# Kernel tuning notes

Measured on AMD Instinct MI355X. Metric: run time of the kernel, lower is better.

Reference implementation:

```python
"""Hybrid streaming-encoder trunk: DEPTH sandwich-normed residual layers.

Even layers: one combined input projection whose columns are split between
  (A) a short gated convolution mixer  y_A = B * dwconv3(C * h_A)  (causal, width 3)
  (B) gated linear attention (GLA) with a low-rank data-dependent forget gate,
      computed chunkwise (CHUNK frames) with a forward recurrence over chunks.
  Outputs of A and B are concatenated and sent through one output projection.
Odd layers: (C) Conformer convolution module (pointwise+GLU -> causal depthwise
  conv width 31 -> LayerNorm -> swish -> pointwise).
Every layer: dense squared-ReLU MLP (hidden 4*D_MODEL).
Every sub-layer: x <- x + RMSNorm_post(f(RMSNorm_pre(x))).

Input  x: (BATCH, SEQ, D_MODEL) float32
Output   : (BATCH, SEQ, D_MODEL)
"""
import jax, jax.numpy as jnp
from jax import lax

D_MODEL = 1024
BATCH = 1
SEQ = 16384
DEPTH = 4

CHUNK = 64
SC_WIDTH = D_MODEL // 2
SC_KERNEL = 3
GLA_HEADS = 4
GLA_DK = D_MODEL // 2 // GLA_HEADS
GLA_DV = D_MODEL // GLA_HEADS
GLA_RANK = 16
GLA_GATE_NORM = 16.0
CF_KERNEL = 31
MLP_HIDDEN = 4 * D_MODEL
EPS = 1e-6

GLA_KEY = GLA_HEADS * GLA_DK
GLA_VAL = GLA_HEADS * GLA_DV
AB_SPLIT = (SC_WIDTH, SC_WIDTH, SC_WIDTH, GLA_KEY, GLA_KEY, GLA_VAL, GLA_VAL, GLA_RANK)
AB_IN = sum(AB_SPLIT)
AB_MIX = SC_WIDTH + GLA_VAL


def rms_norm(x, g):
    xf = x.astype(jnp.float32)
    y = xf * lax.rsqrt(jnp.mean(jnp.square(xf), axis=-1, keepdims=True) + EPS)
    return (y * g.astype(jnp.float32)).astype(x.dtype)


def layer_norm(x, g, b):
    xf = x.astype(jnp.float32)
    mu = jnp.mean(xf, axis=-1, keepdims=True)
    xc = xf - mu
    y = xc * lax.rsqrt(jnp.mean(jnp.square(xc), axis=-1, keepdims=True) + EPS)
    return (y * g.astype(jnp.float32) + b.astype(jnp.float32)).astype(x.dtype)


def causal_depthwise_conv(x, w):
    K, C = w.shape
    return lax.conv_general_dilated(
        x, w[:, None, :].astype(x.dtype), window_strides=(1,), padding=[(K - 1, 0)],
        dimension_numbers=('NWC', 'WIO', 'NWC'), feature_group_count=C)


def split_cols(z, sizes):
    idx, acc = [], 0
    for s in sizes[:-1]:
        acc += s
        idx.append(acc)
    return jnp.split(z, idx, axis=-1)


def gla_chunked(q, k, v, gk, g_out, norm_g):
    """Gated linear attention. q,k,gk: (B,T,GLA_KEY); v,g_out: (B,T,GLA_VAL).
    S_t = diag(alpha_t) S_{t-1} + k_t^T v_t ; o_t = q_t S_t, computed per chunk."""
    B, T, _ = q.shape
    N = T // CHUNK
    out_dtype = v.dtype

    def heads(t, d):
        return t.reshape(B, N, CHUNK, GLA_HEADS, d).transpose(1, 0, 3, 2, 4).astype(jnp.float32)

    qh = heads(q, GLA_DK) * (GLA_DK ** -0.5)
    kh = heads(k, GLA_DK)
    vh = heads(v, GLA_DV)
    gh = heads(jax.nn.log_sigmoid(gk.astype(jnp.float32)) / GLA_GATE_NORM, GLA_DK)
    causal = jnp.tril(jnp.ones((CHUNK, CHUNK), dtype=bool))[None, None, :, :, None]

    def body(S, inp):
        qc, kc, vc, gc = inp
        b = jnp.cumsum(gc, axis=2)
        b_last = b[:, :, -1, :]
        o_inter = jnp.einsum('bhik,bhkv->bhiv', qc * jnp.exp(b), S)
        diff = b[:, :, :, None, :] - b[:, :, None, :, :]
        decay = jnp.where(causal, jnp.exp(jnp.minimum(diff, 0.0)), 0.0)
        attn = jnp.einsum('bhik,bhijk,bhjk->bhij', qc, decay, kc)
        o = o_inter + jnp.einsum('bhij,bhjv->bhiv', attn, vc)
        S_new = S * jnp.exp(b_last)[..., None] + jnp.einsum(
            'bhjk,bhjv->bhkv', kc * jnp.exp(b_last[:, :, None, :] - b), vc)
        return S_new, o

    S0 = jnp.zeros((B, GLA_HEADS, GLA_DK, GLA_DV), jnp.float32)
    _, o = lax.scan(body, S0, (qh, kh, vh, gh))
    o = o.transpose(1, 0, 3, 2, 4).reshape(B, T, GLA_HEADS, GLA_DV)
    o = rms_norm(o, norm_g) * jax.nn.silu(g_out.astype(jnp.float32).reshape(B, T, GLA_HEADS, GLA_DV))
    return o.reshape(B, T, GLA_VAL).astype(out_dtype)


def shortconv_gla_mixer(h, w_in, w_gk2, b_gk2, w_sc, gla_norm_g, w_out):
    z = h @ w_in
    sc_x, sc_b, sc_c, q, k, v, g_out, gk_lr = split_cols(z, AB_SPLIT)
    y_a = sc_b * causal_depthwise_conv(sc_c * sc_x, w_sc)
    gk = gk_lr @ w_gk2 + b_gk2
    y_b = gla_chunked(q, k, v, gk, g_out, gla_norm_g)
    return jnp.concatenate([y_a, y_b], axis=-1) @ w_out


def conformer_conv(h, w_pw1, b_pw1, w_dw, b_dw, ln_g, ln_b, w_pw2, b_pw2):
    u = h @ w_pw1 + b_pw1
    u1, u2 = jnp.split(u, 2, axis=-1)
    u = u1 * jax.nn.sigmoid(u2)
    d = causal_depthwise_conv(u, w_dw) + b_dw
    d = jax.nn.silu(layer_norm(d, ln_g, ln_b))
    return d @ w_pw2 + b_pw2


def setup_inputs(seed: int = 0) -> dict:
    key = jax.random.key(seed)
    ks = iter(jax.random.split(key, 32))
    ne = (DEPTH + 1) // 2
    no = DEPTH // 2
    D = D_MODEL

    def nrm(shape, scale):
        return jax.random.normal(next(ks), shape, jnp.float32) * scale

    def gain(shape):
        return 1.0 + nrm(shape, 0.02)

    return {
        "x": nrm((BATCH, SEQ, D), 1.0),
        "norm_mix_pre": gain((DEPTH, D)),
        "norm_mix_post": gain((DEPTH, D)),
        "norm_mlp_pre": gain((DEPTH, D)),
        "norm_mlp_post": gain((DEPTH, D)),
        "ab_w_in": nrm((ne, D, AB_IN), D ** -0.5),
        "gla_w_gk2": nrm((ne, GLA_RANK, GLA_KEY), GLA_RANK ** -0.5),
        "gla_b_gk2": nrm((ne, GLA_KEY), 0.01),
        "sc_w_conv": nrm((ne, SC_KERNEL, SC_WIDTH), SC_KERNEL ** -0.5),
        "gla_norm_g": gain((ne, GLA_DV)),
        "ab_w_out": nrm((ne, AB_MIX, D), AB_MIX ** -0.5),
        "cf_w_pw1": nrm((no, D, 2 * D), D ** -0.5),
        "cf_b_pw1": nrm((no, 2 * D), 0.01),
        "cf_w_dw": nrm((no, CF_KERNEL, D), CF_KERNEL ** -0.5),
        "cf_b_dw": nrm((no, D), 0.01),
        "cf_ln_g": gain((no, D)),
        "cf_ln_b": nrm((no, D), 0.01),
        "cf_w_pw2": nrm((no, D, D), D ** -0.5),
        "cf_b_pw2": nrm((no, D), 0.01),
        "mlp_w1": nrm((DEPTH, D, MLP_HIDDEN), D ** -0.5),
        "mlp_w2": nrm((DEPTH, MLP_HIDDEN, D), MLP_HIDDEN ** -0.5),
    }


def reference(x, norm_mix_pre, norm_mix_post, norm_mlp_pre, norm_mlp_post,
              ab_w_in, gla_w_gk2, gla_b_gk2, sc_w_conv, gla_norm_g, ab_w_out,
              cf_w_pw1, cf_b_pw1, cf_w_dw, cf_b_dw, cf_ln_g, cf_ln_b, cf_w_pw2, cf_b_pw2,
              mlp_w1, mlp_w2):
    for layer in range(DEPTH):
        i = layer // 2
        h = rms_norm(x, norm_mix_pre[layer])
        if layer % 2 == 0:
            y = shortconv_gla_mixer(h, ab_w_in[i], gla_w_gk2[i], gla_b_gk2[i],
                                    sc_w_conv[i], gla_norm_g[i], ab_w_out[i])
        else:
            y = conformer_conv(h, cf_w_pw1[i], cf_b_pw1[i], cf_w_dw[i], cf_b_dw[i],
                               cf_ln_g[i], cf_ln_b[i], cf_w_pw2[i], cf_b_pw2[i])
        x = x + rms_norm(y, norm_mix_post[layer])
        h = rms_norm(x, norm_mlp_pre[layer])
        y = jnp.square(jax.nn.relu(h @ mlp_w1[layer])) @ mlp_w2[layer]
        x = x + rms_norm(y, norm_mlp_post[layer])
    return x
```

## Files before the change

### kernel.hip

```cpp
#include <hip/hip_runtime.h>
#include <cstdio>
#include <cstdint>
namespace pg8 {
#define PG8_LAS __attribute__((address_space(3)))
typedef unsigned short bf16_t;
typedef short bf16x8 __attribute__((ext_vector_type(8)));
typedef float f32x4 __attribute__((ext_vector_type(4)));
typedef unsigned u32x4 __attribute__((ext_vector_type(4)));
constexpr int BM = 256, BK = 64, HALF = 128, HTB = HALF * BK * 2  , STAGE_BYTES = 8 * HTB, NXCD = 8, WGM = 8;

__host__ __device__ __forceinline__ int lds_byte(int r, int c) { const int st = (r >> 4) * 2 + (c >> 5), rr = r & 15, cc = c & 31, ob = rr * 64 + cc * 2; return st * 1024 + (ob ^ (((ob >> 9) & 1) << 5)); }
__host__ __device__ __forceinline__ void stage_rc(int b, int& R, int& C) { const int st = b / 1024, sb = b % 1024, swz = sb ^ (((sb >> 9) & 1) << 5); R = (st >> 1) * 16 + swz / 64; C = (st & 1) * 32 + (swz % 64) / 2; }
__host__ __device__ __forceinline__ int perm32(int rho) { const int n = rho >> 4, i = rho & 15; return 8 * (i >> 2) + 4 * n + (i & 3); }

struct Unit { int pm, pn; };
struct Gemm { const bf16_t* A; const bf16_t* Bt; int M, N, K; };

struct StaticOrder {
    int nM, nN, nwg, G, c;
    __host__ __device__ void init(int M, int N, int G_, int c_) { nM = M / BM; nN = N / BM; nwg = nM * nN; G = G_; c = c_; }
    __host__ __device__ bool next(int i, Unit& u) const {
        const long L = (long)i * G + c; if (L >= nwg) return false;
        int wgid = (int)L; { const int q = nwg / NXCD, r = nwg % NXCD, xcd = wgid % NXCD, off = wgid / NXCD; wgid = (xcd < r ? xcd * (q + 1) : r * (q + 1) + (xcd - r) * q) + off; }
        const int nig = WGM * nN, gid = wgid / nig, fm = gid * WGM, gsz = (nM - fm) < WGM ? (nM - fm) : WGM;
// ... 36 lines not shown
    __device__ __forceinline__ void operator()(const f32x4 (&acc)[2][2][4][2], const Unit& u, int wr, int wc, int fr, int fq) const {
        const int row0 = u.pm * BM + wr * 64 + fr, col0 = u.pn * BM + wc * 32 + 4 * fq;
        f32x4 bv[2][2];
#pragma unroll
        for (int bj = 0; bj < 2; ++bj)
#pragma unroll
            for (int n = 0; n < 2; ++n) bv[bj][n] = HAS_BIAS ? *(const f32x4*)(bias + col0 + bj * HALF + n * 16) : (f32x4){0.f, 0.f, 0.f, 0.f};
#pragma unroll
        for (int ai = 0; ai < 2; ++ai)
#pragma unroll
            for (int m = 0; m < 4; ++m) { float* rowp = C + (size_t)(row0 + ai * HALF + m * 16) * ldc + col0;
#pragma unroll
                for (int bj = 0; bj < 2; ++bj)
#pragma unroll
                    for (int n = 0; n < 2; ++n) *(f32x4*)(rowp + bj * HALF + n * 16) = acc[ai][bj][m][n] + bv[bj][n]; }
    }
};
struct EpiRelu2 {
    static constexpr bool PERM = true, AFTER_DRAIN = false;
    bf16_t* O; int ldc;
    __device__ __forceinline__ void operator()(const f32x4 (&acc)[2][2][4][2], const Unit& u, int wr, int wc, int fr, int fq) const {
        const int row0 = u.pm * BM + wr * 64 + fr, col0 = u.pn * BM + wc * 32 + 8 * fq;
#pragma unroll
        for (int ai = 0; ai < 2; ++ai)
#pragma unroll
            for (int m = 0; m < 4; ++m) { bf16_t* rowp = O + (size_t)(row0 + ai * HALF + m * 16) * ldc + col0;
#pragma unroll
                for (int bj = 0; bj < 2; ++bj) { f32x4 v0 = acc[ai][bj][m][0], v1 = acc[ai][bj][m][1];
#pragma unroll
                    for (int j = 0; j < 4; ++j) { const float a = fmaxf(v0[j], 0.f), b = fmaxf(v1[j], 0.f); v0[j] = a * a; v1[j] = b * b; }
                    u32x4 w; w.x = cvt_pk_bf16(v0[0], v0[1]); w.y = cvt_pk_bf16(v0[2], v0[3]); w.z = cvt_pk_bf16(v1[0], v1[1]); w.w = cvt_pk_bf16(v1[2], v1[3]);
                    *(u32x4*)(rowp + bj * HALF) = w; } }
    }
};
struct EpiGLU {
    static constexpr bool PERM = true, AFTER_DRAIN = false;
    bf16_t* U; const float* bias;
    __device__ __forceinline__ void operator()(const f32x4 (&acc)[2][2][4][2], const Unit& u, int wr, int wc, int fr, int fq) const {
        const int row0 = u.pm * BM + wr * 64 + fr, col0 = u.pn * HALF + wc * 32 + 8 * fq;
        f32x4 b1[2], b2[2];
#pragma unroll
        for (int n = 0; n < 2; ++n) { b1[n] = *(const f32x4*)(bias + col0 + 4 * n); b2[n] = *(const f32x4*)(bias + 1024 + col0 + 4 * n); }
#pragma unroll
        for (int ai = 0; ai < 2; ++ai)
#pragma unroll
            for (int m = 0; m < 4; ++m) { bf16_t* rowp = U + (size_t)(row0 + ai * HALF + m * 16) * 1024 + col0;
                f32x4 o[2];
#pragma unroll
                for (int n = 0; n < 2; ++n) { const f32x4 a = acc[ai][0][m][n] + b1[n], g = acc[ai][1][m][n] + b2[n];
#pragma unroll
                    for (int j = 0; j < 4; ++j) o[n][j] = a[j] * __builtin_amdgcn_rcpf(1.f + __expf(-g[j])); }
                u32x4 w; w.x = cvt_pk_bf16(o[0][0], o[0][1]); w.y = cvt_pk_bf16(o[0][2], o[0][3]); w.z = cvt_pk_bf16(o[1][0], o[1][1]); w.w = cvt_pk_bf16(o[1][2], o[1][3]);
                *(u32x4*)rowp = w; }
    }
};
}
namespace pg8 {
template <class Epi, class Sched, bool ALIGN_EPI = false, bool SP2 = false>
__device__ __forceinline__ void gemm_phase(PG8_LAS unsigned char* lds, const Gemm g, const Sched& S, const Epi& E) {
    int tid = threadIdx.x; asm volatile("" : "+v"(tid)); const int wid = __builtin_amdgcn_readfirstlane(tid >> 6), lane = tid & 63, wr = wid >> 2, wc = wid & 3, fr = lane & 15, fq = lane >> 4;
    const int K = g.K, nt = K / BK;
    unsigned voffA[2], voffB[2];
#pragma unroll
    for (int i = 0; i < 2; ++i) { int R, C; stage_rc(tid * 16 + i * 8192, R, C); const int Rb = Epi::PERM ? ((R & ~31) + perm32(R & 31)) : R;
        voffA[i] = (unsigned)(R * K + C) * 2u; voffB[i] = (unsigned)(Rb * K + C) * 2u; }
    const size_t kstep = (size_t)(BK * 2);
    const size_t hstep = (size_t)HALF * K * 2;
    const size_t tstep = 2 * hstep;
    const unsigned ldsw = (unsigned)wid * 1024u;
    const int aoff = lds_byte(wr * 64 + fr, fq * 8), boff = lds_byte(wc * 32 + fr, fq * 8);
#define PG8_SA(b, h) (((b) * 2 + (h)) * HTB)
#define PG8_SB(b, h) ((4 + (b) * 2 + (h)) * HTB)
#define PG8_STAGE(bufoff, gbase, voff) do { _Pragma("unroll") for (int _i = 0; _i < 2; ++_i) \
        __builtin_amdgcn_global_load_lds((const unsigned*)((const char*)(gbase) + (voff)[_i]), (PG8_LAS unsigned*)(lds + (bufoff) + ldsw + _i * 8192), 16, 0, 0); } while (0)
#define PG8_LDA(dst, b, h) do { _Pragma("unroll") for (int m = 0; m < 4; ++m) _Pragma("unroll") for (int k = 0; k < 2; ++k) dst[m][k] = *(const PG8_LAS bf16x8*)(lds + PG8_SA(b, h) + aoff + m * 2048 + k * 1024); } while (0)
#define PG8_LDB(dst, b, h) do { _Pragma("unroll") for (int n = 0; n < 2; ++n) _Pragma("unroll") for (int k = 0; k < 2; ++k) dst[n][k] = *(const PG8_LAS bf16x8*)(lds + PG8_SB(b, h) + boff + n * 2048 + k * 1024); } while (0)
#define PG8_MMA(ai, bj, At, Bt) do { __builtin_amdgcn_s_setprio(1); _Pragma("unroll") for (int m = 0; m < 4; ++m) _Pragma("unroll") for (int n = 0; n < 2; ++n) _Pragma("unroll") for (int k = 0; k < 2; ++k) \
        acc[ai][bj][m][n] = __builtin_amdgcn_mfma_f32_16x16x32_bf16(Bt[n][k], At[m][k], acc[ai][bj][m][n], 0, 0, 0); __builtin_amdgcn_s_setprio(0); } while (0)
#define PG8_WAIT_V(n) asm volatile("s_waitcnt vmcnt(" #n ")" ::: "memory")
#define PG8_WAIT_L(n) asm volatile("s_waitcnt lgkmcnt(" #n ")" ::: "memory")
#define PG8_BAR __builtin_amdgcn_s_barrier()
#define PG8_SCHED __builtin_amdgcn_sched_barrier(0)
    Unit cur, nxt; int ui = 0;
    if (!S.next(0, cur)) return;
    f32x4 acc[2][2][4][2];
#pragma unroll
    for (int a = 0; a < 2; ++a)
#pragma unroll
        for (int b = 0; b < 2; ++b)
#pragma unroll
            for (int m = 0; m < 4; ++m)
#pragma unroll
                for (int n = 0; n < 2; ++n) acc[a][b][m][n] = (f32x4){0.f, 0.f, 0.f, 0.f};
    bf16x8 At[4][2], B0[2][2], B1[2][2];
    const char* cA = (const char*)g.A + (size_t)cur.pm * tstep; const char* cB = (const char*)g.Bt + (size_t)cur.pn * tstep;
    S.a_ready(cur);
    if constexpr (SP2) {
        PG8_STAGE(PG8_SB(0, 0), cB, voffB); PG8_STAGE(PG8_SB(0, 1), cB + hstep, voffB); PG8_STAGE(PG8_SA(0, 0), cA, voffA); PG8_STAGE(PG8_SA(0, 1), cA + hstep, voffA);
        if (wr == 1) PG8_BAR;
        PG8_WAIT_V(2); PG8_BAR;
        PG8_STAGE(PG8_SB(1, 0), cB + kstep, voffB); PG8_STAGE(PG8_SA(1, 0), cA + kstep, voffA); PG8_STAGE(PG8_SB(1, 1), cB + hstep + kstep, voffB);
        PG8_WAIT_V(6); PG8_BAR;
    } else {
        PG8_STAGE(PG8_SB(0, 0), cB, voffB); PG8_STAGE(PG8_SA(0, 0), cA, voffA); PG8_STAGE(PG8_SB(0, 1), cB + hstep, voffB); PG8_STAGE(PG8_SA(0, 1), cA + hstep, voffA);
        if (wr == 1) PG8_BAR;
        PG8_WAIT_V(4); PG8_BAR;
// ... 37 lines not shown
            PG8_WAIT_V(6); PG8_BAR; PG8_MMA(1, 1, At, B1); PG8_BAR;
            }
        }
        if constexpr (ALIGN_EPI) { if (wr == 0) PG8_BAR; }
        if constexpr (!Epi::AFTER_DRAIN) { E(acc, cur, wr, wc, fr, fq); S.done(cur); }
        if (!has_next) break;
#pragma unroll
        for (int a = 0; a < 2; ++a)
#pragma unroll
            for (int b = 0; b < 2; ++b)
#pragma unroll
                for (int m = 0; m < 4; ++m)
#pragma unroll
                    for (int n = 0; n < 2; ++n) acc[a][b][m][n] = (f32x4){0.f, 0.f, 0.f, 0.f};
        cur = nxt; cA = nA; cB = nB; ++ui;
        if constexpr (ALIGN_EPI) { if (wr == 1) PG8_BAR; }
    }
    PG8_WAIT_V(0);
    if constexpr (!ALIGN_EPI) { if (wr == 0) PG8_BAR; }
    PG8_BAR;
    if constexpr (Epi::AFTER_DRAIN) { E.fused(acc, cur, wr, wc, fr, fq, lds, wid, lane); S.done(cur); }
#undef PG8_SA
#undef PG8_SB
#undef PG8_STAGE
#undef PG8_LDA
#undef PG8_LDB
#undef PG8_MMA
#undef PG8_WAIT_V
#undef PG8_WAIT_L
#undef PG8_BAR
#undef PG8_SCHED
}
}
#include <hip/hip_cooperative_groups.h>
namespace cg = cooperative_groups;
#define LAS __attribute__((address_space(3)))
typedef unsigned short bf16;
typedef float f32x4 __attribute__((ext_vector_type(4)));
typedef float f32x2 __attribute__((ext_vector_type(2)));
typedef short bf16x8 __attribute__((ext_vector_type(8)));
typedef unsigned u32x4 __attribute__((ext_vector_type(4)));
typedef unsigned u32x2 __attribute__((ext_vector_type(2)));

constexpr int T = 16384, D = 1024, DEPTH = 4, FF = 4096;
constexpr int ZLD = 4608, ZN = 4864, ABIN = 4624, MIXLD = 1536;
constexpr int ZSX = 0, ZSB = 512, ZSC = 1024, ZQ = 1536, ZK = 2048, ZV = 2560, ZG = 3584;
constexpr float EPS = 1e-6f;
constexpr int NWAVES = 8, NTHR = 512;
constexpr int LDS_BYTES = 147456;
constexpr size_t MiB = 1u << 20;
constexpr size_t WS_DEC = 0;
constexpr size_t WS_BAR = 128 * 1024;
constexpr size_t WS_EBL = 256 * 1024;
constexpr size_t WS_W = 1 * MiB;
constexpr size_t WS_H = 30 * MiB;
constexpr size_t WS_BIG = 62 * MiB;
constexpr size_t WS_GK = 254 * MiB;
constexpr size_t WS_END = 255 * MiB;
constexpr size_t WO_MIX1 = 0;
constexpr size_t WO_MIX2_E = (size_t)ZN * D;
constexpr size_t WO_MIX2_O = (size_t)2048 * D;
constexpr size_t WO_W1 = (size_t)ZN * D + (size_t)D * MIXLD;
constexpr size_t WO_W2 = WO_W1 + (size_t)FF * D;
static_assert(WS_W + (WO_W2 + (size_t)FF * D) * 2 <= WS_H, "weights fit");

__device__ __forceinline__ int tid_l() { int t = threadIdx.x; asm volatile("" : "+v"(t)); return t; }
__device__ __forceinline__ float bf2f(unsigned b) { return __uint_as_float(b << 16); }
__device__ __forceinline__ unsigned pkbf(float lo, float hi) { return pg8::cvt_pk_bf16(lo, hi); }
__device__ __forceinline__ float wave_sum(float v) {
#pragma unroll
    for (int o = 1; o < 64; o <<= 1) v += __shfl_xor(v, o);
    return v;
}

template <int MODE>
__device__ __forceinline__ void transpose_item(const float* W, int K, int N, bf16* WT, LAS float* scr, int item, int lane) {
    const int nblk = (N + 31) / 32, kb = item / nblk, nb = item % nblk, k0 = 64 * kb, n0 = 32 * nb;
    const bool ok = (n0 + (lane & 31)) < N;
#pragma unroll 8
    for (int i = 0; i < 32; ++i) { const int kk = 2 * i + (lane >> 5); scr[kk * 33 + (lane & 31)] = ok ? W[(size_t)(k0 + kk) * N + n0 + (lane & 31)] : 0.f; }
    asm volatile("s_waitcnt lgkmcnt(0)" ::: "memory");
    int d0 = n0;
    if (MODE == 1) { const int half = n0 >> 10, c0 = n0 & 1023; d0 = ((c0 >> 7) << 8) + (half << 7) + (c0 & 127); }
    const int c = lane & 7;
#pragma unroll
    for (int j = 0; j < 4; ++j) { const int n = (lane >> 3) + 8 * j; const LAS float* s = scr + (8 * c) * 33 + n;
        u32x4 o; o.x = pkbf(s[0 * 33], s[1 * 33]); o.y = pkbf(s[2 * 33], s[3 * 33]); o.z = pkbf(s[4 * 33], s[5 * 33]); o.w = pkbf(s[6 * 33], s[7 * 33]);
        *(u32x4*)(WT + (size_t)(d0 + n) * K + k0 + 8 * c) = o; }
    asm volatile("s_waitcnt lgkmcnt(0)" ::: "memory");
}

struct Args { const float* in[21]; float* out; unsigned char* ws; int ph_lo, ph_hi; };
__device__ __forceinline__ const float* inp(int i) { const __attribute__((address_space(4))) char* kp = (const __attribute__((address_space(4))) char*)__builtin_amdgcn_kernarg_segment_ptr(); asm volatile("" : "+s"(kp)); return *(const float* const __attribute__((address_space(4)))*)(kp + 8 * i); }

__device__ __forceinline__ void convert_layer(unsigned char* wsp, int l, LAS unsigned char* lds, int gw, int NGW, int wave, int lane) {
    LAS float* scr = (LAS float*)(lds + wave * 8704);
    bf16* Wb = (bf16*)(wsp + WS_W);
    const int i2 = l >> 1;
    const float* w1 = inp(19) + (size_t)l * D * FF; const float* w2 = inp(20) + (size_t)l * FF * D;
    constexpr int I_W1 = (D / 64) * (FF / 32), I_W2 = (FF / 64) * (D / 32);
    if ((l & 1) == 0) {
        const float* win = inp(5) + (size_t)i2 * D * ABIN; const float* wout = inp(10) + (size_t)i2 * MIXLD * D;
        constexpr int I_IN = (D / 64) * ((ABIN + 31) / 32), I_OUT = (MIXLD / 64) * (D / 32);
        constexpr int NIT = I_IN + I_OUT + I_W1 + I_W2;
        for (int it = gw; it < NIT; it += NGW) { int r = it;
            if (r < I_IN) { transpose_item<0>(win, D, ABIN, Wb + WO_MIX1, scr, r, lane); continue; } r -= I_IN;
            if (r < I_OUT) { transpose_item<0>(wout, MIXLD, D, Wb + WO_MIX2_E, scr, r, lane); continue; } r -= I_OUT;
            if (r < I_W1) { transpose_item<0>(w1, D, FF, Wb + WO_W1, scr, r, lane); continue; } r -= I_W1;
            transpose_item<0>(w2, FF, D, Wb + WO_W2, scr, r, lane); }
        u32x4* pz = (u32x4*)(Wb + WO_MIX1 + (size_t)4640 * D); const int nz = (ZN - 4640) * D / 8;
        for (int i = gw * 64 + lane; i < nz; i += NGW * 64) pz[i] = (u32x4){0u, 0u, 0u, 0u};
    } else {
        const float* pw1 = inp(11) + (size_t)i2 * D * 2048; const float* pw2 = inp(17) + (size_t)i2 * D * D;
        constexpr int I_P1 = (D / 64) * (2048 / 32), I_P2 = (D / 64) * (D / 32);
        constexpr int NIT = I_P1 + I_P2 + I_W1 + I_W2;
        for (int it = gw; it < NIT; it += NGW) { int r = it;
            if (r < I_P1) { transpose_item<1>(pw1, D, 2048, Wb + WO_MIX1, scr, r, lane); continue; } r -= I_P1;
            if (r < I_P2) { transpose_item<0>(pw2, D, D, Wb + WO_MIX2_O, scr, r, lane); continue; } r -= I_P2;
            if (r < I_W1) { transpose_item<0>(w1, D, FF, Wb + WO_W1, scr, r, lane); continue; } r -= I_W1;
            transpose_item<0>(w2, FF, D, Wb + WO_W2, scr, r, lane); }
    }
}

template <bool HAS_Y, bool HAS_XD, bool HAS_PRE>
__device__ __forceinline__ void norm_rows(const float* y, const float* xs, float* xd, const float* gpost, const float* gpre, bf16* h, int gw, int NGW, int lane) {
    for (int row = gw; row < T; row += NGW) {
        const f32x4* xr = (const f32x4*)(xs + (size_t)row * D) + lane;
        f32x4 xv[4];
#pragma unroll
        for (int j = 0; j < 4; ++j) xv[j] = xr[64 * j];
        if (HAS_Y) {
            const f32x4* yr = (const f32x4*)(y + (size_t)row * D) + lane; f32x4 yv[4]; float s = 0.f;
#pragma unroll
            for (int j = 0; j < 4; ++j) { yv[j] = yr[64 * j]; s += (yv[j].x * yv[j].x + yv[j].y * yv[j].y) + (yv[j].z * yv[j].z + yv[j].w * yv[j].w); }
            const float r = 1.f / sqrtf(wave_sum(s) * (1.f / D) + EPS);
#pragma unroll
            for (int j = 0; j < 4; ++j) { const f32x4 g = ((const f32x4*)gpost)[64 * j + lane]; xv[j] = xv[j] + yv[j] * r * g; }
        }
        if (HAS_XD) { f32x4* xo = (f32x4*)(xd + (size_t)row * D) + lane;
#pragma unroll
            for (int j = 0; j < 4; ++j) xo[64 * j] = xv[j]; }
        if (HAS_PRE) {
            float s = 0.f;
#pragma unroll
            for (int j = 0; j < 4; ++j) s += (xv[j].x * xv[j].x + xv[j].y * xv[j].y) + (xv[j].z * xv[j].z + xv[j].w * xv[j].w);
            const float r = 1.f / sqrtf(wave_sum(s) * (1.f / D) + EPS);
            u32x2* ho = (u32x2*)(h + (size_t)row * D) + lane;
#pragma unroll
            for (int j = 0; j < 4; ++j) { const f32x4 g = ((const f32x4*)gpre)[64 * j + lane]; const f32x4 v = xv[j] * r * g; u32x2 w; w.x = pkbf(v.x, v.y); w.y = pkbf(v.z, v.w); ho[64 * j] = w; }
        }
    }
}

constexpr int G_QD = 0, G_KD = 17408, G_KLT = 34816, G_VT = 53248, G_P = 90112, G_SEG = 99328, G_EBL = 101376, G_SS = 101888, G_GT = 103936;
#define MFMA16(a, b, c) __builtin_amdgcn_mfma_f32_16x16x32_bf16(a, b, c, 0, 0, 0)
template <bool OUT>
__device__ __forceinline__ void gla_unit(int unit, bf16* z, const float* gklr, const float* wgk2, const float* bgk2, const float* normg, float* E, float* DEC, float* EBLG, bf16* mix, LAS unsigned char* lds) {
    const int tid = tid_l(), lane = tid & 63, w = __builtin_amdgcn_readfirstlane(tid >> 6), r = lane & 15, q = lane >> 4;
    const int g = unit >> 2, h = unit & 3;
    const int seg = w >> 1, k = (w & 1) * 64 + lane, hk = h * 128 + k;
    const int vv = tid & 255, jh = w >> 2;
    f32x4 S[8][2];
    float* Eu = E + (size_t)unit * 32768 + (size_t)w * 4096 + lane;
    if (OUT) {
#pragma unroll
        for (int mt = 0; mt < 8; ++mt)
#pragma unroll
            for (int nt = 0; nt < 2; ++nt)
#pragma unroll
                for (int i = 0; i < 4; ++i) S[mt][nt][i] = Eu[((mt * 2 + nt) * 4 + i) * 64];
    } else {
#pragma unroll
        for (int mt = 0; mt < 8; ++mt)
// ... 313 lines not shown
        unsigned* bar = b.bar;
        __builtin_amdgcn_s_waitcnt(0);
        unsigned nloc = b.st[0], nx = b.st[1];
        if (nloc == 0u) { xcd_barrier_complete(bar, b.x, nloc, nx); b.st[0] = nloc; b.st[1] = nx; }
        const unsigned old = xb_add(&bar[XB_XSUB(b.x)], 1u);
        const unsigned gen = old / nloc;
        if (old + 1u == (gen + 1u) * nloc) {
            __builtin_amdgcn_fence(__ATOMIC_RELEASE, "agent");
            asm volatile("s_waitcnt vmcnt(0)" ::: "memory");
            const unsigned og = xb_add(&bar[XB_TOP], 1u);
            const unsigned tg = og / nx;
            if (og + 1u == (tg + 1u) * nx) xb_add(&bar[XB_TOPGEN], 1u);
            else XB_SPIN(xb_ld(&bar[XB_TOPGEN]) == tg, bar);
            __builtin_amdgcn_fence(__ATOMIC_ACQUIRE, "agent");
            xb_add(&bar[XB_XGEN(b.x)], 1u);
            asm volatile("s_waitcnt vmcnt(0)" ::: "memory");
        } else {
            XB_SPIN(xb_ld(&bar[XB_XGEN(b.x)]) == gen, bar);
            __builtin_amdgcn_fence(__ATOMIC_ACQUIRE, "agent");
            asm volatile("s_waitcnt vmcnt(0)" ::: "memory");
        }
    }
    __syncthreads();
}

__global__ void __launch_bounds__(NTHR, 2) trunk_fwd(Args a) {
    extern __shared__ __attribute__((aligned(16))) unsigned char lds_raw[];
    LAS unsigned char* lds = (LAS unsigned char*)lds_raw;
    cg::grid_group grid = cg::this_grid();
    { volatile LAS unsigned* st0 = (volatile LAS unsigned*)(lds + LDS_BYTES - 16); if (threadIdx.x < 4) st0[threadIdx.x] = 0u; }
    __syncthreads();
    const XcdBarrier xbar = xcd_barrier_post((unsigned*)(a.ws + WS_BAR), (volatile LAS unsigned*)(lds + LDS_BYTES - 16));
    const int G0 = gridDim.x;
#define IDS int bid = blockIdx.x; asm volatile("" : "+s"(bid)); const int tid = tid_l(), lane = tid & 63, wave = __builtin_amdgcn_readfirstlane(tid >> 6), gw = bid * NWAVES + wave, gtid = bid * NTHR + tid; (void)lane; (void)gw; (void)gtid;
    unsigned char* ws = a.ws; float* const xout = a.out;
#define Wb ((bf16*)(wsl + WS_W))
#define Hb ((bf16*)(wsl + WS_H))
#define Eb ((float*)(wsl + WS_H))
#define DEC ((float*)(wsl + WS_DEC))
#define GK ((float*)(wsl + WS_GK))
#define EBLG ((float*)(wsl + WS_EBL))
#define big (wsl + WS_BIG)
#define Z ((bf16*)big)
#define MIX ((bf16*)(big + 144 * MiB))
#define U ((bf16*)big)
#define Dd ((bf16*)(big + 32 * MiB))
#define Ab ((bf16*)big)
#define ymlp ((float*)(big + 128 * MiB))
#define ymix ((float*)(big + ((l & 1) ? 64 * MiB : 0)))
#ifndef PH_LO
#define PH_LO 0
#endif
#ifndef PH_HI
#define PH_HI 33
#endif
    constexpr int lo = PH_LO, hi = PH_HI;
    int ph = 0;
#define PH_BEGIN if (ph >= lo && ph < hi) { IDS unsigned char* wsl = ws; asm volatile("" : "+s"(wsl)); int G = G0; asm volatile("" : "+s"(G)); const int NGW = G * NWAVES, gthreads = G * NTHR; (void)NGW; (void)gthreads;
#define PH_END   if (ph + 1 < hi) { if (ph == lo) grid.sync(); else xcd_barrier(xbar); } } ++ph;

    PH_BEGIN
        convert_layer(wsl, 0, lds, gw, NGW, wave, lane);
        norm_rows<false, false, true>(nullptr, inp(0), nullptr, nullptr, inp(1), Hb, gw, NGW, lane);
    PH_END

    for (int l = 0; l < DEPTH; ++l) {
        const int i2 = l >> 1;
        const bool first = (l == 0);
        if ((l & 1) == 0) {
            PH_BEGIN
                pg8::Gemm g{Hb, Wb + WO_MIX1, T, ZN, D}; pg8::StaticOrder S; S.init(T, ZN, G, bid);
                pg8::EpiZ E{Z, GK};
                pg8::gemm_phase<pg8::EpiZ, pg8::StaticOrder, true, true>(lds, g, S, E);
            PH_END
            PH_BEGIN
                for (int un = bid; un < 256; un += G)
                    gla_unit<false>(un, Z, GK, inp(6) + (size_t)i2 * 16 * 512, inp(7) + (size_t)i2 * 512, inp(9) + (size_t)i2 * 256, Eb, DEC, EBLG, MIX, lds);
                shortconv(Z, inp(8) + (size_t)i2 * 3 * 512, MIX, gtid, gthreads);
            PH_END
            PH_BEGIN
                gla_scan(Eb, DEC, gtid, gthreads);
            PH_END
            PH_BEGIN
                for (int un = bid; un < 256; un += G)
                    gla_unit<true>(un, Z, GK, inp(6) + (size_t)i2 * 16 * 512, inp(7) + (size_t)i2 * 512, inp(9) + (size_t)i2 * 256, Eb, DEC, EBLG, MIX, lds);
            PH_END
            PH_BEGIN
                pg8::Gemm g{MIX, Wb + WO_MIX2_E, T, D, MIXLD}; pg8::StaticOrder S; S.init(T, D, G, bid);
                pg8::EpiF32<false> E{ymix, D, nullptr};
                pg8::gemm_phase<pg8::EpiF32<false>, pg8::StaticOrder, false, true>(lds, g, S, E);
            PH_END
        } else {
            PH_BEGIN
                pg8::Gemm g{Hb, Wb + WO_MIX1, T, 2048, D}; pg8::StaticOrder S; S.init(T, 2048, G, bid);
                pg8::EpiGLU E{U, inp(12) + (size_t)i2 * 2048};
                pg8::gemm_phase<pg8::EpiGLU, pg8::StaticOrder, true, true>(lds, g, S, E);
            PH_END
            PH_BEGIN
                conv_phase(U, inp(13) + (size_t)i2 * 31 * D, inp(14) + (size_t)i2 * D, inp(15) + (size_t)i2 * D, inp(16) + (size_t)i2 * D, Dd, lds, G, bid);
            PH_END
            PH_BEGIN
                pg8::Gemm g{Dd, Wb + WO_MIX2_O, T, D, D}; pg8::StaticOrder S; S.init(T, D, G, bid);
                pg8::EpiF32<true> E{ymix, D, inp(18) + (size_t)i2 * D};
                pg8::gemm_phase<pg8::EpiF32<true>, pg8::StaticOrder, false, true>(lds, g, S, E);
            PH_END
        }
        PH_BEGIN
            norm_rows<true, true, true>(ymix, first ? inp(0) : xout, xout, inp(2) + (size_t)l * D, inp(3) + (size_t)l * D, Hb, gw, NGW, lane);
        PH_END
        PH_BEGIN
            pg8::Gemm g{Hb, Wb + WO_W1, T, FF, D}; pg8::StaticOrder S; S.init(T, FF, G, bid);
            pg8::EpiRelu2 E{Ab, FF};
            pg8::gemm_phase<pg8::EpiRelu2, pg8::StaticOrder, true, true>(lds, g, S, E);
        PH_END
        PH_BEGIN
            pg8::Gemm g{Ab, Wb + WO_W2, T, D, FF}; pg8::StaticOrder S; S.init(T, D, G, bid);
            pg8::EpiF32<false> E{ymlp, D, nullptr};
            pg8::gemm_phase<pg8::EpiF32<false>, pg8::StaticOrder, false, true>(lds, g, S, E);
        PH_END
        PH_BEGIN
            if (l + 1 < DEPTH) convert_layer(wsl, l + 1, lds, gw, NGW, wave, lane);
            if (l + 1 < DEPTH) norm_rows<true, true, true>(ymlp, xout, xout, inp(4) + (size_t)l * D, inp(1) + (size_t)(l + 1) * D, Hb, gw, NGW, lane);
            else norm_rows<true, true, false>(ymlp, xout, xout, inp(4) + (size_t)l * D, nullptr, Hb, gw, NGW, lane);
        PH_END
    }
}

extern "C" void kernel_launch(void* const* d_in, const int* in_sizes, int n_in, void* d_out, int out_size, void* d_ws, size_t ws_size, hipStream_t stream) {
    static int grid = 0;
    if (grid == 0) {
        if (n_in != 21 || out_size != T * D || ws_size < WS_END) { fprintf(stderr, "kernel_launch: unexpected shapes (n_in %d out %d ws %zu)\n", n_in, out_size, ws_size); grid = -1; return; }
        int dev = 0, cus = 0, per_cu = 0;
        hipGetDevice(&dev); hipDeviceGetAttribute(&cus, hipDeviceAttributeMultiprocessorCount, dev);
        if (hipFuncSetAttribute((const void*)trunk_fwd, hipFuncAttributeMaxDynamicSharedMemorySize, LDS_BYTES) != hipSuccess) { fprintf(stderr, "kernel_launch: hipFuncSetAttribute failed\n"); grid = -1; return; }
        if (hipOccupancyMaxActiveBlocksPerMultiprocessor(&per_cu, (const void*)trunk_fwd, NTHR, LDS_BYTES) != hipSuccess || per_cu < 1) { fprintf(stderr, "kernel_launch: occupancy query failed (%d)\n", per_cu); (void)hipGetLastError(); per_cu = 1; }
        grid = cus * per_cu; if (grid > 256) grid = 256;
    }
    if (grid < 0) return;
    Args a{};
    for (int i = 0; i < 21; ++i) a.in[i] = (const float*)d_in[i];
    a.out = (float*)d_out; a.ws = (unsigned char*)d_ws; a.ph_lo = 0; a.ph_hi = 33;
    if (hipMemsetAsync((char*)d_ws + WS_BAR, 0, 16384, stream) != hipSuccess) { fprintf(stderr, "kernel_launch: memset failed\n"); return; }
    void* args[] = {&a};
    hipError_t e = hipLaunchCooperativeKernel((const void*)trunk_fwd, dim3(grid), dim3(NTHR), args, LDS_BYTES, stream);
    if (e != hipSuccess) fprintf(stderr, "cooperative launch failed: %s (grid %d)\n", hipGetErrorString(e), grid);
}
```

Measured before the change: 2.829 ms.

## Fuse residual RMSNorms into GEMM epilogues with cross-workgroup row stats

Removes the separate norm_rows phases after the mixer and MLP output projections. Their residual-add plus post/pre RMSNorm now runs inside the GEMM epilogue, with per-row partial sums of squares exchanged across the four column-tile workgroups of a row block through global slots and spin counters. Weight conversion is also split and moved into other phases (GLA scan, conv, W1 GEMM), which cuts the phase count from 33 to 25 and removes grid barriers and one fp32 round trip per sublayer. The cost is that workgroups spin-wait on each other, so the kernel now requires exactly 256 co-resident workgroups, and a larger workspace region is memset each call.

```diff
diff --git a/kernel.hip b/kernel.hip
--- a/kernel.hip
+++ b/kernel.hip
@@ -112,6 +112,88 @@
                     for (int j = 0; j < 4; ++j) o[n][j] = a[j] * __builtin_amdgcn_rcpf(1.f + __expf(-g[j])); }
                 u32x4 w; w.x = cvt_pk_bf16(o[0][0], o[0][1]); w.y = cvt_pk_bf16(o[0][2], o[0][3]); w.z = cvt_pk_bf16(o[1][0], o[1][1]); w.w = cvt_pk_bf16(o[1][2], o[1][3]);
                 *(u32x4*)rowp = w; }
+    }
+};
+
+struct RmsStats {
+    float* xbuf;
+    unsigned* cnt;
+    __device__ __forceinline__ void run(const f32x4 (&v)[2][2][4][2], const Unit& u, int wr, int wc, int fr, int fq, PG8_LAS unsigned char* lds, int wid, int lane) const {
+        PG8_LAS float* P = (PG8_LAS float*)lds;
+        PG8_LAS float* S = (PG8_LAS float*)(lds + 4096);
+#pragma unroll
+        for (int ai = 0; ai < 2; ++ai)
+#pragma unroll
+            for (int m = 0; m < 4; ++m) {
+                float s = 0.f;
+#pragma unroll
+                for (int bj = 0; bj < 2; ++bj)
+#pragma unroll
+                    for (int n = 0; n < 2; ++n) { const f32x4 x = v[ai][bj][m][n]; s += (x[0] * x[0] + x[1] * x[1]) + (x[2] * x[2] + x[3] * x[3]); }
+                s += __shfl_xor(s, 16); s += __shfl_xor(s, 32);
+                if (fq == 0) P[(ai * HALF + wr * 64 + m * 16 + fr) * 4 + wc] = s;
+            }
+        asm volatile("s_waitcnt lgkmcnt(0)" ::: "memory"); __builtin_amdgcn_s_barrier(); asm volatile("" ::: "memory");
+        const int row = wid * 32 + (lane & 31);
+        if (lane < 32) { const f32x4 p = *(const PG8_LAS f32x4*)(P + row * 4); const float t = (p[0] + p[1]) + (p[2] + p[3]);
+            __hip_atomic_store(xbuf + ((size_t)(u.pm * BM + row) * 4 + u.pn), t, __ATOMIC_RELAXED, __HIP_MEMORY_SCOPE_AGENT); }
+        asm volatile("s_waitcnt vmcnt(0)" ::: "memory");
+        if (lane == 0) __hip_atomic_fetch_add(cnt + 64 * u.pm, 1u, __ATOMIC_RELAXED, __HIP_MEMORY_SCOPE_AGENT);
+        if (wid == 0) {
+            unsigned sp = 0u;
+            while ((unsigned)__builtin_amdgcn_readfirstlane(__hip_atomic_load(cnt + 64 * u.pm, __ATOMIC_RELAXED, __HIP_MEMORY_SCOPE_AGENT)) < 32u) { __builtin_amdgcn_s_sleep(2); if (++sp > (1u << 22)) break; }
+            __builtin_amdgcn_fence(__ATOMIC_ACQUIRE, "agent");
+        }
+        asm volatile("s_waitcnt vmcnt(0) lgkmcnt(0)" ::: "memory"); __builtin_amdgcn_s_barrier(); asm volatile("" ::: "memory");
+        if (lane < 32) { const float* slot = xbuf + (size_t)(u.pm * BM + row) * 4; float t = 0.f;
+#pragma unroll
+            for (int i = 0; i < 4; ++i) t += __hip_atomic_load(slot + i, __ATOMIC_RELAXED, __HIP_MEMORY_SCOPE_AGENT);
+            S[row] = 1.0f / sqrtf(t * (1.0f / 1024.0f) + 1e-6f); }
+        asm volatile("s_waitcnt lgkmcnt(0)" ::: "memory"); __builtin_amdgcn_s_barrier(); asm volatile("" ::: "memory");
+    }
+};
+template <bool HAS_BIAS, bool HAS_PRE> struct EpiNorm {
+    static constexpr bool PERM = false, AFTER_DRAIN = true;
+    const float* xs; float* xd; bf16_t* H; const float* bias; const float* gpost; const float* gpre; RmsStats st1, st2;
+    __device__ __forceinline__ void fused(f32x4 (&acc)[2][2][4][2], const Unit& u, int wr, int wc, int fr, int fq, PG8_LAS unsigned char* lds, int wid, int lane) const {
+        typedef unsigned u32x2v __attribute__((ext_vector_type(2)));
+        const PG8_LAS float* S = (const PG8_LAS float*)(lds + 4096);
+        const int col0 = u.pn * BM + wc * 32 + 4 * fq;
+        if (HAS_BIAS) {
+#pragma unroll
+            for (int bj = 0; bj < 2; ++bj)
+#pragma unroll
+                for (int n = 0; n < 2; ++n) { const f32x4 bv = *(const f32x4*)(bias + col0 + bj * HALF + n * 16);
+#pragma unroll
+                    for (int ai = 0; ai < 2; ++ai)
+#pragma unroll
+                        for (int m = 0; m < 4; ++m) acc[ai][bj][m][n] += bv; }
+        }
+        st1.run(acc, u, wr, wc, fr, fq, lds, wid, lane);
+#pragma unroll
+        for (int ai = 0; ai < 2; ++ai)
+#pragma unroll
+            for (int m = 0; m < 4; ++m) { const int r = ai * HALF + wr * 64 + m * 16 + fr; const float rs = S[r]; const size_t off = (size_t)(u.pm * BM + r) * 1024 + col0;
+#pragma unroll
+                for (int bj = 0; bj < 2; ++bj)
+#pragma unroll
+                    for (int n = 0; n < 2; ++n) { const f32x4 xv = *(const f32x4*)(xs + off + bj * HALF + n * 16); const f32x4 gv = *(const f32x4*)(gpost + col0 + bj * HALF + n * 16);
+                        const f32x4 o = xv + acc[ai][bj][m][n] * rs * gv; acc[ai][bj][m][n] = o; *(f32x4*)(xd + off + bj * HALF + n * 16) = o; }
+                asm volatile("" : "+v"(acc[ai][0][m][0]), "+v"(acc[ai][0][m][1]), "+v"(acc[ai][1][m][0]), "+v"(acc[ai][1][m][1]));
+                if (m & 1) asm volatile("" ::: "memory"); }
+        if (HAS_PRE) {
+            st2.run(acc, u, wr, wc, fr, fq, lds, wid, lane);
+#pragma unroll
+            for (int ai = 0; ai < 2; ++ai)
+#pragma unroll
+                for (int m = 0; m < 4; ++m) { const int r = ai * HALF + wr * 64 + m * 16 + fr; const float rs = S[r]; const size_t off = (size_t)(u.pm * BM + r) * 1024 + col0;
+#pragma unroll
+                    for (int bj = 0; bj < 2; ++bj)
+#pragma unroll
+                        for (int n = 0; n < 2; ++n) { const f32x4 gv = *(const f32x4*)(gpre + col0 + bj * HALF + n * 16); const f32x4 o = acc[ai][bj][m][n] * rs * gv;
+                            u32x2v w; w.x = cvt_pk_bf16(o[0], o[1]); w.y = cvt_pk_bf16(o[2], o[3]); *(u32x2v*)(H + off + bj * HALF + n * 16) = w; }
+                    asm volatile("" ::: "memory"); }
+        }
     }
 };
 }
@@ -255,6 +337,8 @@
 constexpr size_t WS_DEC = 0;
 constexpr size_t WS_BAR = 128 * 1024;
 constexpr size_t WS_EBL = 256 * 1024;
+constexpr size_t WS_CNT = 768 * 1024;
+constexpr size_t WS_X1 = 30 * MiB - 512 * 1024, WS_X2 = 30 * MiB - 256 * 1024;
 constexpr size_t WS_W = 1 * MiB;
 constexpr size_t WS_H = 30 * MiB;
 constexpr size_t WS_BIG = 62 * MiB;
@@ -265,7 +349,7 @@
 constexpr size_t WO_MIX2_O = (size_t)2048 * D;
 constexpr size_t WO_W1 = (size_t)ZN * D + (size_t)D * MIXLD;
 constexpr size_t WO_W2 = WO_W1 + (size_t)FF * D;
-static_assert(WS_W + (WO_W2 + (size_t)FF * D) * 2 <= WS_H, "weights fit");
+static_assert(WS_W + (WO_W2 + (size_t)FF * D) * 2 <= WS_X1, "weights fit");
 
 __device__ __forceinline__ int tid_l() { int t = threadIdx.x; asm volatile("" : "+v"(t)); return t; }
 __device__ __forceinline__ float bf2f(unsigned b) { return __uint_as_float(b << 16); }
@@ -296,32 +380,31 @@
 struct Args { const float* in[21]; float* out; unsigned char* ws; int ph_lo, ph_hi; };
 __device__ __forceinline__ const float* inp(int i) { const __attribute__((address_space(4))) char* kp = (const __attribute__((address_space(4))) char*)__builtin_amdgcn_kernarg_segment_ptr(); asm volatile("" : "+s"(kp)); return *(const float* const __attribute__((address_space(4)))*)(kp + 8 * i); }
 
+template <int PART>
 __device__ __forceinline__ void convert_layer(unsigned char* wsp, int l, LAS unsigned char* lds, int gw, int NGW, int wave, int lane) {
     LAS float* scr = (LAS float*)(lds + wave * 8704);
-    bf16* Wb = (bf16*)(wsp + WS_W);
+    bf16* Wb_ = (bf16*)(wsp + WS_W);
     const int i2 = l >> 1;
-    const float* w1 = inp(19) + (size_t)l * D * FF; const float* w2 = inp(20) + (size_t)l * FF * D;
-    constexpr int I_W1 = (D / 64) * (FF / 32), I_W2 = (FF / 64) * (D / 32);
-    if ((l & 1) == 0) {
+    if (PART == 1) {
+        const float* w1 = inp(19) + (size_t)l * D * FF; const float* w2 = inp(20) + (size_t)l * FF * D;
+        constexpr int I_W1 = (D / 64) * (FF / 32), I_W2 = (FF / 64) * (D / 32);
+        for (int it = gw; it < I_W1 + I_W2; it += NGW) {
+            if (it < I_W1) transpose_item<0>(w1, D, FF, Wb_ + WO_W1, scr, it, lane);
+            else transpose_item<0>(w2, FF, D, Wb_ + WO_W2, scr, it - I_W1, lane); }
+    } else if ((l & 1) == 0) {
         const float* win = inp(5) + (size_t)i2 * D * ABIN; const float* wout = inp(10) + (size_t)i2 * MIXLD * D;
         constexpr int I_IN = (D / 64) * ((ABIN + 31) / 32), I_OUT = (MIXLD / 64) * (D / 32);
-        constexpr int NIT = I_IN + I_OUT + I_W1 + I_W2;
-        for (int it = gw; it < NIT; it += NGW) { int r = it;
-            if (r < I_IN) { transpose_item<0>(win, D, ABIN, Wb + WO_MIX1, scr, r, lane); continue; } r -= I_IN;
-            if (r < I_OUT) { transpose_item<0>(wout, MIXLD, D, Wb + WO_MIX2_E, scr, r, lane); continue; } r -= I_OUT;
-            if (r < I_W1) { transpose_item<0>(w1, D, FF, Wb + WO_W1, scr, r, lane); continue; } r -= I_W1;
-            transpose_item<0>(w2, FF, D, Wb + WO_W2, scr, r, lane); }
-        u32x4* pz = (u32x4*)(Wb + WO_MIX1 + (size_t)4640 * D); const int nz = (ZN - 4640) * D / 8;
+        for (int it = gw; it < I_IN + I_OUT; it += NGW) {
+            if (it < I_IN) transpose_item<0>(win, D, ABIN, Wb_ + WO_MIX1, scr, it, lane);
+            else transpose_item<0>(wout, MIXLD, D, Wb_ + WO_MIX2_E, scr, it - I_IN, lane); }
+        u32x4* pz = (u32x4*)(Wb_ + WO_MIX1 + (size_t)4640 * D); const int nz = (ZN - 4640) * D / 8;
         for (int i = gw * 64 + lane; i < nz; i += NGW * 64) pz[i] = (u32x4){0u, 0u, 0u, 0u};
     } else {
         const float* pw1 = inp(11) + (size_t)i2 * D * 2048; const float* pw2 = inp(17) + (size_t)i2 * D * D;
         constexpr int I_P1 = (D / 64) * (2048 / 32), I_P2 = (D / 64) * (D / 32);
-        constexpr int NIT = I_P1 + I_P2 + I_W1 + I_W2;
-        for (int it = gw; it < NIT; it += NGW) { int r = it;
-            if (r < I_P1) { transpose_item<1>(pw1, D, 2048, Wb + WO_MIX1, scr, r, lane); continue; } r -= I_P1;
-            if (r < I_P2) { transpose_item<0>(pw2, D, D, Wb + WO_MIX2_O, scr, r, lane); continue; } r -= I_P2;
-            if (r < I_W1) { transpose_item<0>(w1, D, FF, Wb + WO_W1, scr, r, lane); continue; } r -= I_W1;
-            transpose_item<0>(w2, FF, D, Wb + WO_W2, scr, r, lane); }
+        for (int it = gw; it < I_P1 + I_P2; it += NGW) {
+            if (it < I_P1) transpose_item<1>(pw1, D, 2048, Wb_ + WO_MIX1, scr, it, lane);
+            else transpose_item<0>(pw2, D, D, Wb_ + WO_MIX2_O, scr, it - I_P1, lane); }
     }
 }
 
@@ -741,7 +824,7 @@
 #define PH_LO 0
 #endif
 #ifndef PH_HI
-#define PH_HI 33
+#define PH_HI 25
 #endif
     constexpr int lo = PH_LO, hi = PH_HI;
     int ph = 0;
@@ -749,10 +832,11 @@
 #define PH_END   if (ph + 1 < hi) { if (ph == lo) grid.sync(); else xcd_barrier(xbar); } } ++ph;
 
     PH_BEGIN
-        convert_layer(wsl, 0, lds, gw, NGW, wave, lane);
+        convert_layer<0>(wsl, 0, lds, gw, NGW, wave, lane);
         norm_rows<false, false, true>(nullptr, inp(0), nullptr, nullptr, inp(1), Hb, gw, NGW, lane);
     PH_END
 
+#define STATS(bank) pg8::RmsStats{(float*)(wsl + (((bank) & 1) ? WS_X2 : WS_X1)), (unsigned*)(wsl + WS_CNT) + (size_t)(bank) * 4096}
     for (int l = 0; l < DEPTH; ++l) {
         const int i2 = l >> 1;
         const bool first = (l == 0);
@@ -769,6 +853,7 @@
             PH_END
             PH_BEGIN
                 gla_scan(Eb, DEC, gtid, gthreads);
+                convert_layer<1>(wsl, l, lds, gw, NGW, wave, lane);
             PH_END
             PH_BEGIN
                 for (int un = bid; un < 256; un += G)
@@ -776,8 +861,8 @@
             PH_END
             PH_BEGIN
                 pg8::Gemm g{MIX, Wb + WO_MIX2_E, T, D, MIXLD}; pg8::StaticOrder S; S.init(T, D, G, bid);
-                pg8::EpiF32<false> E{ymix, D, nullptr};
-                pg8::gemm_phase<pg8::EpiF32<false>, pg8::StaticOrder, false, true>(lds, g, S, E);
+                pg8::EpiNorm<false, true> E{first ? inp(0) : xout, xout, Hb, nullptr, inp(2) + (size_t)l * D, inp(3) + (size_t)l * D, STATS(l * 4 + 0), STATS(l * 4 + 1)};
+                pg8::gemm_phase<pg8::EpiNorm<false, true>, pg8::StaticOrder, false, true>(lds, g, S, E);
             PH_END
         } else {
             PH_BEGIN
@@ -786,31 +871,28 @@
                 pg8::gemm_phase<pg8::EpiGLU, pg8::StaticOrder, true, true>(lds, g, S, E);
             PH_END
             PH_BEGIN
+                convert_layer<1>(wsl, l, lds, gw, NGW, wave, lane);
+                __syncthreads();
                 conv_phase(U, inp(13) + (size_t)i2 * 31 * D, inp(14) + (size_t)i2 * D, inp(15) + (size_t)i2 * D, inp(16) + (size_t)i2 * D, Dd, lds, G, bid);
             PH_END
             PH_BEGIN
                 pg8::Gemm g{Dd, Wb + WO_MIX2_O, T, D, D}; pg8::StaticOrder S; S.init(T, D, G, bid);
-                pg8::EpiF32<true> E{ymix, D, inp(18) + (size_t)i2 * D};
-                pg8::gemm_phase<pg8::EpiF32<true>, pg8::StaticOrder, false, true>(lds, g, S, E);
+                pg8::EpiNorm<true, true> E{xout, xout, Hb, inp(18) + (size_t)i2 * D, inp(2) + (size_t)l * D, inp(3) + (size_t)l * D, STATS(l * 4 + 0), STATS(l * 4 + 1)};
+                pg8::gemm_phase<pg8::EpiNorm<true, true>, pg8::StaticOrder, false, true>(lds, g, S, E);
             PH_END
         }
         PH_BEGIN
-            norm_rows<true, true, true>(ymix, first ? inp(0) : xout, xout, inp(2) + (size_t)l * D, inp(3) + (size_t)l * D, Hb, gw, NGW, lane);
-        PH_END
-        PH_BEGIN
+            if (l + 1 < DEPTH) { convert_layer<0>(wsl, l + 1, lds, gw, NGW, wave, lane); __syncthreads(); }
             pg8::Gemm g{Hb, Wb + WO_W1, T, FF, D}; pg8::StaticOrder S; S.init(T, FF, G, bid);
             pg8::EpiRelu2 E{Ab, FF};
             pg8::gemm_phase<pg8::EpiRelu2, pg8::StaticOrder, true, true>(lds, g, S, E);
         PH_END
         PH_BEGIN
             pg8::Gemm g{Ab, Wb + WO_W2, T, D, FF}; pg8::StaticOrder S; S.init(T, D, G, bid);
-            pg8::EpiF32<false> E{ymlp, D, nullptr};
-            pg8::gemm_phase<pg8::EpiF32<false>, pg8::StaticOrder, false, true>(lds, g, S, E);
-        PH_END
-        PH_BEGIN
-            if (l + 1 < DEPTH) convert_layer(wsl, l + 1, lds, gw, NGW, wave, lane);
-            if (l + 1 < DEPTH) norm_rows<true, true, true>(ymlp, xout, xout, inp(4) + (size_t)l * D, inp(1) + (size_t)(l + 1) * D, Hb, gw, NGW, lane);
-            else norm_rows<true, true, false>(ymlp, xout, xout, inp(4) + (size_t)l * D, nullptr, Hb, gw, NGW, lane);
+            if (l + 1 < DEPTH) { pg8::EpiNorm<false, true> E{xout, xout, Hb, nullptr, inp(4) + (size_t)l * D, inp(1) + (size_t)(l + 1) * D, STATS(l * 4 + 2), STATS(l * 4 + 3)};
+                pg8::gemm_phase<pg8::EpiNorm<false, true>, pg8::StaticOrder, false, true>(lds, g, S, E); }
+            else { pg8::EpiNorm<false, false> E{xout, xout, Hb, nullptr, inp(4) + (size_t)l * D, nullptr, STATS(l * 4 + 2), STATS(l * 4 + 3)};
+                pg8::gemm_phase<pg8::EpiNorm<false, false>, pg8::StaticOrder, false, true>(lds, g, S, E); }
         PH_END
     }
 }
@@ -824,12 +906,13 @@
         if (hipFuncSetAttribute((const void*)trunk_fwd, hipFuncAttributeMaxDynamicSharedMemorySize, LDS_BYTES) != hipSuccess) { fprintf(stderr, "kernel_launch: hipFuncSetAttribute failed\n"); grid = -1; return; }
         if (hipOccupancyMaxActiveBlocksPerMultiprocessor(&per_cu, (const void*)trunk_fwd, NTHR, LDS_BYTES) != hipSuccess || per_cu < 1) { fprintf(stderr, "kernel_launch: occupancy query failed (%d)\n", per_cu); (void)hipGetLastError(); per_cu = 1; }
         grid = cus * per_cu; if (grid > 256) grid = 256;
+        if (grid != 256) { fprintf(stderr, "kernel_launch: this kernel needs exactly 256 co-resident workgroups (got %d)\n", grid); grid = -1; return; }
     }
     if (grid < 0) return;
     Args a{};
     for (int i = 0; i < 21; ++i) a.in[i] = (const float*)d_in[i];
-    a.out = (float*)d_out; a.ws = (unsigned char*)d_ws; a.ph_lo = 0; a.ph_hi = 33;
-    if (hipMemsetAsync((char*)d_ws + WS_BAR, 0, 16384, stream) != hipSuccess) { fprintf(stderr, "kernel_launch: memset failed\n"); return; }
+    a.out = (float*)d_out; a.ws = (unsigned char*)d_ws; a.ph_lo = 0; a.ph_hi = 25;
+    if (hipMemsetAsync(d_ws, 0, 1u << 20, stream) != hipSuccess) { fprintf(stderr, "kernel_launch: memset failed\n"); return; }
     void* args[] = {&a};
     hipError_t e = hipLaunchCooperativeKernel((const void*)trunk_fwd, dim3(grid), dim3(NTHR), args, LDS_BYTES, stream);
     if (e != hipSuccess) fprintf(stderr, "cooperative launch failed: %s (grid %d)\n", hipGetErrorString(e), grid);
```

After: 2.665 ms. 1.06x faster.
